# Performance work log

Hardware: AMD Instinct MI355X
Metric: run time of the kernel (lower is better)

The kernel has to match this reference:

```python
import math
import jax, jax.numpy as jnp
from jax import lax
import numpy as np

D_MODEL = 1024
BATCH = 4
SEQ = 4096
DEPTH = 4

GRID_W = 64
CTX_LEN = 256
HEAD_DIM = 64
A_HEADS = 4
A_KV_HEADS = 2
B_HEADS = 4
B_QK_DIM = HEAD_DIM // 2
C_HEADS = 4
NA_KH = 8
NA_KW = 16
S5_GROUPS = 16
S5_GROUP_CH = 16
S5_STATE = 64
S5_DT_MIN = 1e-3
S5_DT_MAX = 1e-1

A_WIDTH = A_HEADS * HEAD_DIM
A_KV_WIDTH = A_KV_HEADS * HEAD_DIM
B_WIDTH = B_HEADS * HEAD_DIM
C_WIDTH = C_HEADS * HEAD_DIM
S5_WIDTH = S5_GROUPS * S5_GROUP_CH
MIX_WIDTH = A_WIDTH + B_WIDTH + C_WIDTH + S5_WIDTH
IN_SIZES = (A_WIDTH, A_KV_WIDTH, A_KV_WIDTH, A_WIDTH,
            B_WIDTH, B_WIDTH, B_WIDTH, B_WIDTH,
            C_WIDTH, C_WIDTH, C_WIDTH, C_WIDTH,
            S5_WIDTH, S5_WIDTH)
IN_WIDTH = sum(IN_SIZES)
IN_SPLITS = tuple(int(s) for s in np.cumsum(IN_SIZES)[:-1])

Q_BLOCK = 128
ROPE_BASE = 10000.0
RMS_EPS = 1e-6
LN_EPS = 1e-5
DEEPNORM_ALPHA = (2 * DEPTH) ** 0.25
DEEPNORM_BETA = (8 * DEPTH) ** -0.25


def rms_norm(x, g):
    xf = x.astype(jnp.float32)
    y = xf * lax.rsqrt(jnp.mean(xf * xf, axis=-1, keepdims=True) + RMS_EPS)
    return (y * g).astype(x.dtype)


def layer_norm(x, g, b):
    xf = x.astype(jnp.float32)
    mu = jnp.mean(xf, axis=-1, keepdims=True)
    var = jnp.mean(jnp.square(xf - mu), axis=-1, keepdims=True)
    return ((xf - mu) * lax.rsqrt(var + LN_EPS) * g + b).astype(x.dtype)


def softmax32(s):
    return jax.nn.softmax(s.astype(jnp.float32), axis=-1)


def rope_1d(x, pos):
    half = x.shape[-1] // 2
    inv = ROPE_BASE ** (-jnp.arange(half, dtype=jnp.float32) / half)
    ang = pos.astype(jnp.float32)[:, None] * inv
    cos, sin = jnp.cos(ang).astype(x.dtype), jnp.sin(ang).astype(x.dtype)
    x1, x2 = x[..., :half], x[..., half:]
    return jnp.concatenate([x1 * cos - x2 * sin, x1 * sin + x2 * cos], axis=-1)


def rope_2d(x, row, col):
    h = x.shape[-1] // 2
    return jnp.concatenate([rope_1d(x[..., :h], row), rope_1d(x[..., h:], col)], axis=-1)


def split_heads(t, n):
    b, s, _ = t.shape
    return t.reshape(b, s, n, -1).transpose(0, 2, 1, 3)


def merge_heads(t):
    b, n, s, d = t.shape
    return t.transpose(0, 2, 1, 3).reshape(b, s, n * d)


def sweep_query_blocks(fn, qs):
    def to_blocks(q):
        qb = q.reshape(q.shape[:-2] + (q.shape[-2] // Q_BLOCK, Q_BLOCK, q.shape[-1]))
        return jnp.moveaxis(qb, -3, 0)
    out = lax.map(fn, tuple(to_blocks(q) for q in qs))
    out = jnp.moveaxis(out, 0, -3)
    return out.reshape(out.shape[:-3] + (-1, out.shape[-1]))


def attend(q, k, v, scale):
    p = softmax32(jnp.einsum('bkrqd,bktd->bkrqt', q, k) * scale).astype(v.dtype)
    return jnp.einsum('bkrqt,bktd->bkrqd', p, v)


def gqa_mixer(q_l, k_l, v_l, q_c, k_c, v_c, qn_g, kn_g, row, col, need_ctx):
    rep = A_HEADS // A_KV_HEADS
    scale = HEAD_DIM ** -0.5
    q = rope_2d(rms_norm(split_heads(q_l, A_HEADS), qn_g), row, col)
    k = rope_2d(rms_norm(split_heads(k_l, A_KV_HEADS), kn_g), row, col)
    v = split_heads(v_l, A_KV_HEADS)
    kc = rms_norm(split_heads(k_c, A_KV_HEADS), kn_g)
    vc = split_heads(v_c, A_KV_HEADS)
    k_all = jnp.concatenate([k, kc], axis=2)
    v_all = jnp.concatenate([v, vc], axis=2)

    def group(t):
        b, _, s, d = t.shape
        return t.reshape(b, A_KV_HEADS, rep, s, d)

    def ungroup(o):
        return o.reshape(o.shape[0], A_HEADS, o.shape[3], o.shape[4])

    o = sweep_query_blocks(lambda qs: attend(qs[0], k_all, v_all, scale), (group(q),))
    y_lat = merge_heads(ungroup(o))
    y_ctx = None
    if need_ctx:
        qc = group(rms_norm(split_heads(q_c, A_HEADS), qn_g))
        y_ctx = merge_heads(ungroup(attend(qc, kc, vc, scale)))
    return y_lat, y_ctx


def diff_attend(q1, q2, k1, k2, v, lam, scale):
    p1 = softmax32(jnp.einsum('bhqd,bhtd->bhqt', q1, k1) * scale)
    p2 = softmax32(jnp.einsum('bhqd,bhtd->bhqt', q2, k2) * scale)
    return jnp.einsum('bhqt,bhtd->bhqd', (p1 - lam * p2).astype(v.dtype), v)


def diff_mixer(q_l, k_l, v_l, q_c, k_c, v_c, lq1, lk1, lq2, lk2, subln_g, lam_init, row, col, need_ctx):
    scale = B_QK_DIM ** -0.5
    f32 = jnp.float32
    q = split_heads(q_l, B_HEADS)
    k = split_heads(k_l, B_HEADS)
    v = split_heads(v_l, B_HEADS)
    q1, q2 = rope_2d(q[..., :B_QK_DIM], row, col), rope_2d(q[..., B_QK_DIM:], row, col)
    k1, k2 = rope_2d(k[..., :B_QK_DIM], row, col), rope_2d(k[..., B_QK_DIM:], row, col)
    qc = split_heads(q_c, B_HEADS)
    kc = split_heads(k_c, B_HEADS)
    vc = split_heads(v_c, B_HEADS)
    kc1, kc2 = kc[..., :B_QK_DIM], kc[..., B_QK_DIM:]
    k1_all = jnp.concatenate([k1, kc1], axis=2)
    k2_all = jnp.concatenate([k2, kc2], axis=2)
    v_all = jnp.concatenate([v, vc], axis=2)
    lam = (jnp.exp(jnp.sum(lq1.astype(f32) * lk1.astype(f32)))
           - jnp.exp(jnp.sum(lq2.astype(f32) * lk2.astype(f32))) + lam_init)

    def post(o):
        return merge_heads(rms_norm(o, subln_g) * (1.0 - lam_init))

    o = sweep_query_blocks(
        lambda qs: diff_attend(qs[0], qs[1], k1_all, k2_all, v_all, lam, scale), (q1, q2))
    y_lat = post(o)
    y_ctx = None
    if need_ctx:
        y_ctx = post(diff_attend(qc[..., :B_QK_DIM], qc[..., B_QK_DIM:], kc1, kc2, vc, lam, scale))
    return y_lat, y_ctx


def na_mixer(q_l, k_l, v_l, q_c, k_c, v_c, rpb, need_ctx):
    bsz, seq, _ = q_l.shape
    rows = seq // GRID_W
    kh = min(NA_KH, rows)
    scale = HEAD_DIM ** -0.5
    q = split_heads(q_l, C_HEADS)
    k = split_heads(k_l, C_HEADS)
    v = split_heads(v_l, C_HEADS)
    kc = split_heads(k_c, C_HEADS)
    vc = split_heads(v_c, C_HEADS)

    def grid(t):
        return t.reshape(t.shape[0], t.shape[1], rows, GRID_W, t.shape[-1])

    qg, kg, vg = grid(q), grid(k), grid(v)
    wcol = jnp.arange(GRID_W)
    col_start = jnp.clip(wcol - NA_KW // 2, 0, GRID_W - NA_KW)
    col_idx = col_start[:, None] + jnp.arange(NA_KW)[None, :]
    dc_idx = col_idx - wcol[:, None] + (NA_KW - 1)

    def row_fn(args):
        r, q_row = args
        rs = jnp.clip(r - kh // 2, 0, rows - kh)
        k_win = lax.dynamic_slice_in_dim(kg, rs, kh, axis=2)[:, :, :, col_idx]
        v_win = lax.dynamic_slice_in_dim(vg, rs, kh, axis=2)[:, :, :, col_idx]
        dr_idx = rs + jnp.arange(kh) - r + (NA_KH - 1)
        bias = rpb[:, dr_idx[None, :, None], dc_idx[:, None, :]]
        s_win = jnp.einsum('bhwd,bhiwjd->bhwij', q_row, k_win) * scale + bias
        s_ctx = jnp.einsum('bhwd,bhtd->bhwt', q_row, kc) * scale
        b_, h_, w_ = s_win.shape[:3]
        p = softmax32(jnp.concatenate([s_win.reshape(b_, h_, w_, kh * NA_KW), s_ctx], axis=-1)).astype(v.dtype)
        p_win = p[..., :kh * NA_KW].reshape(b_, h_, w_, kh, NA_KW)
        p_ctx = p[..., kh * NA_KW:]
        return (jnp.einsum('bhwij,bhiwjd->bhwd', p_win, v_win)
                + jnp.einsum('bhwt,bhtd->bhwd', p_ctx, vc))

    out = lax.map(row_fn, (jnp.arange(rows), jnp.moveaxis(qg, 2, 0)))
    out = jnp.moveaxis(out, 0, 2).reshape(q.shape)
    y_lat = merge_heads(out)
    y_ctx = None
    if need_ctx:
        y_ctx = merge_heads(attend(split_heads(q_c, C_HEADS)[:, :, None], kc, vc, scale)[:, :, 0])
    return y_lat, y_ctx


def s5_discretise(a_re, a_im, log_dt, b_re, b_im):
    f32 = jnp.float32
    lam = lax.complex(a_re.astype(f32), a_im.astype(f32))
    dt = jnp.exp(log_dt.astype(f32))[:, None]
    lam_bar = jnp.exp(lam * dt)
    b = lax.complex(b_re.astype(f32), b_im.astype(f32))
    b_bar = ((lam_bar - 1.0) / lam)[..., None] * b
    return lam_bar, b_bar


def _ssm_combine(e1, e2):
    a1, b1 = e1
    a2, b2 = e2
    return a1 * a2, a2 * b1 + b2


def s5_scan(u, lam_bar, b_bar, h0, reverse):
    bu = jnp.einsum('gpc,blgc->blgp', b_bar, u.astype(jnp.complex64))
    if reverse:
        bu = jnp.flip(bu, axis=1)
    if h0 is not None:
        bu = bu.at[:, 0].add(lam_bar * h0)
    a = jnp.broadcast_to(lam_bar, bu.shape)
    _, h = lax.associative_scan(_ssm_combine, (a, bu), axis=1)
    h_last = h[:, -1]
    if reverse:
        h = jnp.flip(h, axis=1)
    return h, h_last


def s5_mixer(u_l, u_c, a_re, a_im, log_dt, b_re, b_im, c_re, c_im, d_skip, w_glu, need_ctx):
    f32 = jnp.float32

    def to_groups(u):
        return u.reshape(u.shape[0], u.shape[1], S5_GROUPS, S5_GROUP_CH)

    ug, ucg = to_groups(u_l), to_groups(u_c)
    disc_f = s5_discretise(a_re[0], a_im[0], log_dt[0], b_re[0], b_im[0])
    disc_b = s5_discretise(a_re[1], a_im[1], log_dt[1], b_re[1], b_im[1])
    c_f = lax.complex(c_re[0].astype(f32), c_im[0].astype(f32))
    c_b = lax.complex(c_re[1].astype(f32), c_im[1].astype(f32))

    def readout(h_f, h_b, u):
        y = (jnp.einsum('gcp,blgp->blgc', c_f, h_f).real
             + jnp.einsum('gcp,blgp->blgc', c_b, h_b).real)
        y = y.reshape(u.shape).astype(u.dtype) + d_skip * u
        z = jax.nn.gelu(y) @ w_glu
        z_val, z_gate = jnp.split(z, 2, axis=-1)
        return z_val * jax.nn.sigmoid(z_gate)

    hc_f, hf_last = s5_scan(ucg, disc_f[0], disc_f[1], None, False)
    hc_b, hb_last = s5_scan(ucg, disc_b[0], disc_b[1], None, True)
    hl_f, _ = s5_scan(ug, disc_f[0], disc_f[1], hf_last, False)
    hl_b, _ = s5_scan(ug, disc_b[0], disc_b[1], hb_last, True)
    y_lat = readout(hl_f, hl_b, u_l)
    y_ctx = readout(hc_f, hc_b, u_c) if need_ctx else None
    return y_lat, y_ctx

# ... rest of the reference not shown
```

## Files before the change

### kernel.hip

```cpp
#include <hip/hip_runtime.h>
#include <hip/hip_cooperative_groups.h>
#include <cstdint>
#include <cstdio>
#include <math.h>
namespace cg = cooperative_groups;

constexpr int D = 1024, NB = 4, S = 4096, NL = 4, GW = 64, CT = 256;
constexpr int T = S + CT;
constexpr int MT = NB * T;
constexpr int NP = 3328;
constexpr int AQ = 0, AK = 256, AV = 384, AG = 512, BQ = 768, BK = 1024, BV = 1280, BG = 1536, CQ = 1792, CK = 2048, CV = 2304, CG = 2560, DU = 2816, DG = 3072;
constexpr float RMS_EPS = 1e-6f, LN_EPS = 1e-5f;
constexpr float ALPHA = 1.681792830507429f;
constexpr float LOG2E = 1.4426950408889634f;
constexpr float C2A = 0.125f * LOG2E;
constexpr float C2B = 0.17677669529663687f * LOG2E;
constexpr int NCH = T / 64;
constexpr int NWAVES = 8, NTHR = 512;

typedef unsigned short bf16_t;
typedef float f32x4 __attribute__((ext_vector_type(4)));
typedef unsigned u32x4 __attribute__((ext_vector_type(4)));
typedef unsigned u32x2 __attribute__((ext_vector_type(2)));
#define LAS __attribute__((address_space(3)))
// ... 598 lines not shown
            PW pw, pw2; float f = 1.f, f2 = 1.f; bool resc = false;
            {
                f32x16 p0 = f32x16{}, p1 = f32x16{};
#pragma unroll
                for (int d0 = 0; d0 < 2; ++d0) {
                    const bf16x8 b0 = *(const LAS bf16x8*)(kp + d0 * 2048), b1 = *(const LAS bf16x8*)(kp + d0 * 2048 + 512);
                    p0 = ATT_MFMA(b0, qr[d0], p0); p1 = ATT_MFMA(b1, qr[d0], p1);
                }
                const float rm = rowmax(p0, p1);
                if (!started) mhat = rm;
                else if (__any(rm - mhat > THR)) { const float mn = __builtin_fmaxf(mhat, rm); f = __builtin_amdgcn_exp2f(mhat - mn); mhat = mn; l_reg *= f; resc = true; }
#pragma unroll
                for (int r = 0; r < 16; ++r) { p0[r] = __builtin_amdgcn_exp2f(p0[r] - mhat); p1[r] = __builtin_amdgcn_exp2f(p1[r] - mhat); }
                l_reg += rowsum(p0, p1);
                packp(pw, p0, p1);
            }
            {
                f32x16 q0 = f32x16{}, q1 = f32x16{};
#pragma unroll
                for (int d0 = 2; d0 < 4; ++d0) {
                    const bf16x8 b0 = *(const LAS bf16x8*)(kp + d0 * 2048), b1 = *(const LAS bf16x8*)(kp + d0 * 2048 + 512);
                    q0 = ATT_MFMA(b0, qr[d0], q0); q1 = ATT_MFMA(b1, qr[d0], q1);
                }
                const float rm = rowmax(q0, q1);
                if (!started) mhat2 = rm;
                else if (__any(rm - mhat2 > THR)) { const float mn = __builtin_fmaxf(mhat2, rm); f2 = __builtin_amdgcn_exp2f(mhat2 - mn); mhat2 = mn; l_reg2 *= f2; resc = true; }
#pragma unroll
                for (int r = 0; r < 16; ++r) { q0[r] = __builtin_amdgcn_exp2f(q0[r] - mhat2); q1[r] = __builtin_amdgcn_exp2f(q1[r] - mhat2); }
                l_reg2 += rowsum(q0, q1);
                packp(pw2, q0, q1);
            }
            if (resc) {
                if (hi == 0) { wsf[r32] = f; wsf[32 + r32] = f2; }
#pragma unroll
                for (int d_ = 0; d_ < 2; ++d_)
#pragma unroll
                    for (int r = 0; r < 16; ++r) { o[d_][r] *= wsf[crow(r, hi)]; o2[d_][r] *= wsf[32 + crow(r, hi)]; }
            }
            started = true;
#pragma unroll
            for (int d0 = 0; d0 < 2; ++d0) {
                bf16x8 vf[4]; vfrags(vf, vb, d0);
#pragma unroll
                for (int ks = 0; ks < 4; ++ks) { o[d0] = ATT_MFMA(__builtin_bit_cast(bf16x8, pw.w[ks]), vf[ks], o[d0]); o2[d0] = ATT_MFMA(__builtin_bit_cast(bf16x8, pw2.w[ks]), vf[ks], o2[d0]); }
            }
        }
    }
    { auto rr = __builtin_amdgcn_permlane32_swap(__float_as_uint(l_reg), __float_as_uint(l_reg), false, false); l_reg = __uint_as_float(rr[0]) + __uint_as_float(rr[1]); }
    if (VAR == 1) { auto rr = __builtin_amdgcn_permlane32_swap(__float_as_uint(l_reg2), __float_as_uint(l_reg2), false, false); l_reg2 = __uint_as_float(rr[0]) + __uint_as_float(rr[1]); }
    if (hi == 0) { wsf[r32] = 1.f / l_reg; if (VAR == 1) wsf[32 + r32] = lc.lam / l_reg2; }
#pragma unroll
    for (int r = 0; r < 16; ++r) {
        const int orow = crow(r, hi); const float a1 = wsf[orow];
        if (VAR == 1) { const float a2 = wsf[32 + orow]; ost[orow * 64 + r32] = o[0][r] * a1 - o2[0][r] * a2; ost[orow * 64 + 32 + r32] = o[1][r] * a1 - o2[1][r] * a2; }
        else { ost[orow * 64 + r32] = o[0][r] * a1; ost[orow * 64 + 32 + r32] = o[1][r] * a1; }
    }
    asm volatile("s_waitcnt lgkmcnt(0)" ::: "memory");
    const size_t mrow0 = rowb + u.qrow0 + wid * 32;
#pragma unroll
    for (int i = 0; i < 4; ++i) {
        const int row = i * 8 + (lane >> 3), ch = lane & 7;
        const f32x4 x0 = *(const LAS f32x4*)(ost + row * 64 + ch * 8), x1 = *(const LAS f32x4*)(ost + row * 64 + ch * 8 + 4);
        float v[8] = {x0[0], x0[1], x0[2], x0[3], x1[0], x1[1], x1[2], x1[3]};
        if (VAR == 1) {
            float ss = 0.f;
#pragma unroll
            for (int e = 0; e < 8; ++e) ss += v[e] * v[e];
            ss += __shfl_xor(ss, 1); ss += __shfl_xor(ss, 2); ss += __shfl_xor(ss, 4);
            const float rs = rsqrtf(ss * (1.f / 64.f) + RMS_EPS) * lc.one_m_lam_init;
            const f32x4 g0 = *(const f32x4*)(p.subln_g + lc.l * 64 + ch * 8), g1 = *(const f32x4*)(p.subln_g + lc.l * 64 + ch * 8 + 4);
            const float gg[8] = {g0[0], g0[1], g0[2], g0[3], g1[0], g1[1], g1[2], g1[3]};
#pragma unroll
            for (int e = 0; e < 8; ++e) v[e] *= rs * gg[e];
        }
        const u32x4 gt = *(const u32x4*)(p.P + (mrow0 + row) * NP + GOFF + u.h * 64 + ch * 8);
        u32x4 w;
#pragma unroll
        for (int e = 0; e < 4; ++e) { const float ga = __uint_as_float(gt[e] << 16), gb = __uint_as_float(gt[e] & 0xffff0000u); w[e] = cvtpk(v[2 * e] * ga, v[2 * e + 1] * gb); }
        *(u32x4*)(p.A + (mrow0 + row) * D + YOFF + u.h * 64 + ch * 8) = w;
    }
    asm volatile("s_waitcnt lgkmcnt(0)\n\ts_barrier" ::: "memory");
#undef ATT_TROW
#undef ATT_DMA
}

__device__ __forceinline__ void attn_phase(const Params& p, int l, LAS unsigned char* lds, int v, int G, int tid_in) {
    float d1 = 0.f, d2 = 0.f;
    for (int i = 0; i < 32; ++i) { d1 += p.lq1[l * 32 + i] * p.lk1[l * 32 + i]; d2 += p.lq2[l * 32 + i] * p.lk2[l * 32 + i]; }
    const float lam_init = 0.8f - 0.6f * expf(-0.3f * (float)l);
    LayerConst lc{l, expf(d1) - expf(d2) + lam_init, 1.f - lam_init};
    const bool need_ctx = l < NL - 1;
    for (int uidx = v; uidx < 256; uidx += G) {
        { UnitDesc u; u.var = 0; u.b = uidx >> 6; u.kvh = (uidx >> 5) & 1; u.h = u.kvh * 2 + ((uidx >> 4) & 1); u.qrow0 = (uidx & 15) * 256; u.f0 = 0; u.n0 = 68; u.f1 = 0; u.n1 = 0; attn_unit<0>(p, u, lc, lds, tid_in); }
        { UnitDesc u; u.var = 1; u.b = uidx >> 6; u.h = (uidx >> 4) & 3; u.kvh = u.h; u.qrow0 = (uidx & 15) * 256; u.f0 = 0; u.n0 = 68; u.f1 = 0; u.n1 = 0; attn_unit<1>(p, u, lc, lds, tid_in); }
        { UnitDesc u; u.var = 2; u.b = uidx >> 6; u.h = (uidx >> 4) & 3; u.kvh = u.h; const int qb = uidx & 15; u.qrow0 = qb * 256;
          const int ra = min(max(4 * qb - 4, 0), 56), rb = min(max(4 * qb + 3 - 4, 0), 56) + 8; u.f0 = 64; u.n0 = 4; u.f1 = ra; u.n1 = rb - ra; attn_unit<2>(p, u, lc, lds, tid_in); }
    }
    if (need_ctx) {
        for (int uidx = v; uidx < 48; uidx += G) {
            const int var = uidx >> 4, b = (uidx >> 2) & 3, h = uidx & 3;
            UnitDesc u; u.var = var; u.b = b; u.h = h; u.kvh = var == 0 ? (h >> 1) : h; u.qrow0 = S; u.f0 = 64; u.n0 = 4; u.f1 = 0; u.n1 = 0;
            if (var == 0) attn_unit<0>(p, u, lc, lds, tid_in); else if (var == 1) attn_unit<1>(p, u, lc, lds, tid_in); else attn_unit<2>(p, u, lc, lds, tid_in);
        }
    }
}
}
namespace s5m {
typedef short bf16x8 __attribute__((ext_vector_type(8)));
constexpr int NCK = T / 16;
constexpr int TT_SZ = 31 * 256, E_SZ = 2 * 128 * 256, F_SZ = 2 * 256 * 128;
#define S5_MFMA(a, b, c) __builtin_amdgcn_mfma_f32_16x16x32_bf16(a, b, c, 0, 0, 0)
__device__ __forceinline__ void build_a(const Params& p, int gw, int ngw, int lane) {
    for (int it = gw * 64 + lane; it < NL * 2 * 16 * 64; it += ngw * 64) {
        const size_t ip = (size_t)it; const int ig = it >> 6;
        float* dsc = p.disc + ip * 34;
        const double ar = p.a_re[ip], ai = p.a_im[ip], dt = exp((double)p.log_dt[ig]);
        const double e = exp(ar * dt), lr = e * cos(ai * dt), li = e * sin(ai * dt);
        const double nr = lr - 1.0, ni = li, den = ar * ar + ai * ai; const double cr = (nr * ar + ni * ai) / den, ci = (ni * ar - nr * ai) / den;
        dsc[0] = (float)lr; dsc[1] = (float)li;
        for (int c = 0; c < 16; ++c) { const double br = p.b_re[ip * 16 + c], bi = p.b_im[ip * 16 + c]; dsc[2 + c] = (float)(cr * br - ci * bi); dsc[18 + c] = (float)(cr * bi + ci * br); }
        double pr = 1.0, pi = 0.0; float* lp = p.lampow + ip * 34;
        for (int k = 0; k <= 16; ++k) { lp[2 * k] = (float)pr; lp[2 * k + 1] = (float)pi; if (k < 16) { const double tr = pr * lr - pi * li, ti = pr * li + pi * lr; pr = tr; pi = ti; } }
        const double a_r = pr, a_i = pi; double qr = pr, qi = pi; float* ap = p.apow + ip * 32;
        for (int j = 1; j <= 16; ++j) { ap[2 * (j - 1)] = (float)qr; ap[2 * (j - 1) + 1] = (float)qi; const double tr = qr * a_r - qi * a_i, ti = qr * a_i + qi * a_r; qr = tr; qi = ti; }
    }
}
__device__ __forceinline__ void build_b(const Params& p, int gw, int ngw, int lane) {
    constexpr int NE = NL * 16 * 2 * 128 * 32;
    for (int it = gw * 64 + lane; it < NE; it += ngw * 64) {
        {
            const int half = it & 1, s = (it >> 1) & 15, row = (it >> 5) & 127, dir = (it >> 12) & 1, lg = it >> 13, g = lg & 15, l = lg >> 4;
            const int part = row & 1, st = row >> 1; const size_t ip = (size_t)((l * 2 + dir) * 16 + g) * 64 + st;
            const int k = dir == 0 ? 15 - s : s; const float wr = p.lampow[ip * 34 + 2 * k], wi = p.lampow[ip * 34 + 2 * k + 1];
            float v[8];
#pragma unroll
            for (int c = 0; c < 8; ++c) { const float br = p.disc[ip * 34 + 2 + half * 8 + c], bi = p.disc[ip * 34 + 18 + half * 8 + c]; v[c] = part == 0 ? wr * br - wi * bi : wr * bi + wi * br; }
            u32x4 o; o.x = pk2(v[0], v[1]); o.y = pk2(v[2], v[3]); o.z = pk2(v[4], v[5]); o.w = pk2(v[6], v[7]);
            *(u32x4*)(p.Etab + (size_t)it * 8) = o;
        }
        {
            const int k8 = it & 15, row = (it >> 4) & 255, dir = (it >> 12) & 1, lg = it >> 13, g = lg & 15, l = lg >> 4;
            const int st0 = k8 * 4, t = row >> 4, c = row & 15; const size_t ig = (size_t)((l * 2 + dir) * 16 + g);
            const int k = dir == 0 ? t + 1 : 16 - t;
            float v[8];
#pragma unroll
            for (int j = 0; j < 4; ++j) {
                const size_t ip = ig * 64 + st0 + j; const float wr = p.lampow[ip * 34 + 2 * k], wi = p.lampow[ip * 34 + 2 * k + 1];
                const float cr = p.c_re[(ig * 16 + c) * 64 + st0 + j], ci = p.c_im[(ig * 16 + c) * 64 + st0 + j];
                v[2 * j] = cr * wr - ci * wi; v[2 * j + 1] = -(cr * wi + ci * wr);
            }
            u32x4 o; o.x = pk2(v[0], v[1]); o.y = pk2(v[2], v[3]); o.z = pk2(v[4], v[5]); o.w = pk2(v[6], v[7]);
            *(u32x4*)(p.Ftab + (size_t)it * 8) = o;
        }
    }
    for (int it = gw * 64 + lane; it < NL * 16 * 31 * 256; it += ngw * 64) {
        const int cc = it & 15, c = (it >> 4) & 15, ti = (it >> 8) % 31, lg = it / (31 * 256), g = lg & 15, l = lg >> 4;
        float acc = 0.f;
        for (int dir = 0; dir < 2; ++dir) {
            if ((dir == 0 && ti < 15) || (dir == 1 && ti > 15)) continue;
            const int tau = dir == 0 ? ti - 15 : 15 - ti;
            const size_t ig = (size_t)((l * 2 + dir) * 16 + g);
            const float* cre = p.c_re + (ig * 16 + c) * 64; const float* cim = p.c_im + (ig * 16 + c) * 64;
            for (int st = 0; st < 64; ++st) {
                const size_t ip = ig * 64 + st;
                const float wr = p.lampow[ip * 34 + 2 * tau], wi = p.lampow[ip * 34 + 2 * tau + 1];
                const float br = p.disc[ip * 34 + 2 + cc], bi = p.disc[ip * 34 + 18 + cc];
                const float xr = wr * br - wi * bi, xi = wr * bi + wi * br;
                acc += cre[st] * xr - cim[st] * xi;
            }
        }
        p.Ttab[(size_t)it] = f2bf(acc);
    }
}
constexpr int L_HIN = 0, L_UT = NCK * 512, L_S5END = L_UT + 2 * 8192;
template <int CTRL> __device__ __forceinline__ float dppf(float x) { return __int_as_float(__builtin_amdgcn_update_dpp(0, __float_as_int(x), CTRL, 0xf, 0xf, true)); }
template <int CTRL> __device__ __forceinline__ void hs_stage(f32x4& X, float a0r, float a0i, float a1r, float a1i) {
    const float y0 = dppf<CTRL>(X[0]), y1 = dppf<CTRL>(X[1]), y2 = dppf<CTRL>(X[2]), y3 = dppf<CTRL>(X[3]);
    X[0] += a0r * y0 - a0i * y1; X[1] += a0r * y1 + a0i * y0; X[2] += a1r * y2 - a1i * y3; X[3] += a1r * y3 + a1i * y2;
}
template <int DIR> __device__ __forceinline__ void scan_tile(f32x4& X, f32x4& Cin, const float (&a1)[2][2], const float (&apos)[2][2], int lane, int nn) {
    constexpr int B = DIR == 0 ? 0x110 : 0x100;
    float p0r = a1[0][0], p0i = a1[0][1], p1r = a1[1][0], p1i = a1[1][1];
    hs_stage<B + 1>(X, p0r, p0i, p1r, p1i);
    { const float t0 = p0r * p0r - p0i * p0i, t1 = 2.f * p0r * p0i, t2 = p1r * p1r - p1i * p1i, t3 = 2.f * p1r * p1i; p0r = t0; p0i = t1; p1r = t2; p1i = t3; }
    hs_stage<B + 2>(X, p0r, p0i, p1r, p1i);
    { const float t0 = p0r * p0r - p0i * p0i, t1 = 2.f * p0r * p0i, t2 = p1r * p1r - p1i * p1i, t3 = 2.f * p1r * p1i; p0r = t0; p0i = t1; p1r = t2; p1i = t3; }
    hs_stage<B + 4>(X, p0r, p0i, p1r, p1i);
    { const float t0 = p0r * p0r - p0i * p0i, t1 = 2.f * p0r * p0i, t2 = p1r * p1r - p1i * p1i, t3 = 2.f * p1r * p1i; p0r = t0; p0i = t1; p1r = t2; p1i = t3; }
    hs_stage<B + 8>(X, p0r, p0i, p1r, p1i);
    f32x4 Tt;
    Tt[0] = X[0] + apos[0][0] * Cin[0] - apos[0][1] * Cin[1]; Tt[1] = X[1] + apos[0][0] * Cin[1] + apos[0][1] * Cin[0];
    Tt[2] = X[2] + apos[1][0] * Cin[2] - apos[1][1] * Cin[3]; Tt[3] = X[3] + apos[1][0] * Cin[3] + apos[1][1] * Cin[2];
    f32x4 Ex; const bool first = DIR == 0 ? nn == 0 : nn == 15;
#pragma unroll
    for (int i = 0; i < 4; ++i) { const float sh = dppf<B + 1>(Tt[i]); Ex[i] = first ? Cin[i] : sh; }
    const int src = DIR == 0 ? ((lane & 48) | 15) : (lane & 48);
#pragma unroll
    for (int i = 0; i < 4; ++i) Cin[i] = __shfl(Tt[i], src);
    X = Ex;
}
__device__ __forceinline__ void unit(const Params& p, int l, int b, int g, LAS unsigned char* lds, int tid_in) {
    const int tid = opaque_v(tid_in), lane = tid & 63, wave = __builtin_amdgcn_readfirstlane(tid >> 6), nn = lane & 15, kg = lane >> 4;
    const size_t rowb = (size_t)b * T;
    LAS unsigned char* HIN = lds + L_HIN; LAS unsigned char* UT = lds + L_UT;
    const int sj = tid >> 5, sq = tid & 31;
    const bf16_t* usrc = p.P + (rowb + sj * 16 + (sq >> 1)) * NP + DU + g * 16 + (sq & 1) * 8;
    const int udst = sj * 512 + ((sq ^ sj) * 16);
#define S5_ULOAD(cb) (*(const u32x4*)(usrc + (size_t)(cb) * 256 * NP))
#define S5_UWRITE(cb, r) (*(LAS u32x4*)(UT + ((cb) & 1) * 8192 + udst) = (r))
#define S5_UFRAG(cb, kb) (*(const LAS bf16x8*)(UT + ((cb) & 1) * 8192 + nn * 512 + ((((2 * (kb) + (kg >> 1)) * 2 + (kg & 1)) ^ nn) * 16)))
    const int kbase = 32 * wave + 4 * kg;
#define S5_SHADDR(cb, rb) (HIN + ((cb) * 16 + nn) * 512 + ((((kbase + 16 * (rb)) >> 3) ^ nn) * 16) + ((kbase + 16 * (rb)) & 7) * 2)
    {
        const bf16_t* E = p.Etab + (size_t)(l * 16 + g) * E_SZ;
        bf16x8 af[2][8];
#pragma unroll
        for (int rb = 0; rb < 2; ++rb)
#pragma unroll
            for (int kb = 0; kb < 8; ++kb) af[rb][kb] = *(const bf16x8*)(E + (size_t)(wave * 32 + rb * 16 + nn) * 256 + kb * 32 + kg * 8);
        u32x4 r1, r2;
        { const u32x4 r0 = S5_ULOAD(0); r1 = S5_ULOAD(1); S5_UWRITE(0, r0); } __syncthreads();
#pragma unroll 1
        for (int cb = 0; cb < 17; ++cb) {
            if (cb + 2 < 17) r2 = S5_ULOAD(cb + 2);
            f32x4 a0 = {0.f, 0.f, 0.f, 0.f}, a1 = {0.f, 0.f, 0.f, 0.f};
#pragma unroll
            for (int kb = 0; kb < 8; ++kb) { const bf16x8 bfr = S5_UFRAG(cb, kb); a0 = S5_MFMA(af[0][kb], bfr, a0); a1 = S5_MFMA(af[1][kb], bfr, a1); }
            { u32x2 w; w.x = pk2(a0[0], a0[1]); w.y = pk2(a0[2], a0[3]); *(LAS u32x2*)S5_SHADDR(cb, 0) = w; w.x = pk2(a1[0], a1[1]); w.y = pk2(a1[2], a1[3]); *(LAS u32x2*)S5_SHADDR(cb, 1) = w; }
            if (cb + 1 < 17) S5_UWRITE(cb + 1, r1);
            __syncthreads();
            r1 = r2;
        }
    }
    {
        const int dir = wave >> 2;
        float ap[2][2][2], apos[2][2][2];
#pragma unroll
        for (int rb = 0; rb < 2; ++rb)
#pragma unroll
            for (int j = 0; j < 2; ++j) {
                const int st = 16 * (wave & 3) + 8 * rb + 2 * kg + j; const float* t = p.apow + ((size_t)((l * 2 + dir) * 16 + g) * 64 + st) * 32;
                ap[rb][j][0] = t[0]; ap[rb][j][1] = t[1];
                const int e = dir == 0 ? nn : 15 - nn; apos[rb][j][0] = t[2 * e]; apos[rb][j][1] = t[2 * e + 1];
            }
        f32x4 C0 = {0.f, 0.f, 0.f, 0.f}, C1 = {0.f, 0.f, 0.f, 0.f};
#pragma unroll 1
        for (int i = 0; i < 17; ++i) {
            const int cb = i == 0 ? 16 : (dir == 0 ? i - 1 : 16 - i);
            LAS u32x2* q0 = (LAS u32x2*)S5_SHADDR(cb, 0); LAS u32x2* q1 = (LAS u32x2*)S5_SHADDR(cb, 1);
            const u32x2 s0 = *q0, s1 = *q1;
            f32x4 x0 = {__uint_as_float(s0.x << 16), __uint_as_float(s0.x & 0xffff0000u), __uint_as_float(s0.y << 16), __uint_as_float(s0.y & 0xffff0000u)};
            f32x4 x1 = {__uint_as_float(s1.x << 16), __uint_as_float(s1.x & 0xffff0000u), __uint_as_float(s1.y << 16), __uint_as_float(s1.y & 0xffff0000u)};
            if (dir == 0) { scan_tile<0>(x0, C0, ap[0], apos[0], lane, nn); scan_tile<0>(x1, C1, ap[1], apos[1], lane, nn); }
            else { scan_tile<1>(x0, C0, ap[0], apos[0], lane, nn); scan_tile<1>(x1, C1, ap[1], apos[1], lane, nn); }
            u32x2 w; w.x = pk2(x0[0], x0[1]); w.y = pk2(x0[2], x0[3]); *q0 = w; w.x = pk2(x1[0], x1[1]); w.y = pk2(x1[2], x1[3]); *q1 = w;
        }
    }
    __syncthreads();
    {
        const bf16_t* Tt = p.Ttab + (size_t)(l * 16 + g) * TT_SZ; const bf16_t* F = p.Ftab + (size_t)(l * 16 + g) * F_SZ;
        bf16x8 at[2][8], afq[2][8];
#pragma unroll
        for (int rb = 0; rb < 2; ++rb) {
            const int t = wave * 2 + rb;
#pragma unroll
            for (int kb = 0; kb < 8; ++kb) {
                const int s = 2 * kb + (kg >> 1), half = kg & 1, ti = t - s + 15;
                at[rb][kb] = *(const bf16x8*)(Tt + (size_t)(ti * 16 + nn) * 16 + half * 8);
                afq[rb][kb] = *(const bf16x8*)(F + (size_t)((kb >> 2) * 256 + t * 16 + nn) * 128 + (kb & 3) * 32 + kg * 8);
            }
        }
        const float* dsk = p.s5_d + l * 256 + g * 16 + kg * 4;
        const float d0 = dsk[0], d1 = dsk[1], d2 = dsk[2], d3 = dsk[3];
        u32x4 r0 = S5_ULOAD(0), r1 = S5_ULOAD(1), r2 = S5_ULOAD(2);
        S5_UWRITE(0, r0); __syncthreads();
#pragma unroll
        for (int cb = 0; cb < 17; ++cb) {
            if (cb + 3 < 17) r0 = S5_ULOAD(cb + 3);
            const int n = cb * 16 + nn;
            f32x4 a0 = {0.f, 0.f, 0.f, 0.f}, a1 = {0.f, 0.f, 0.f, 0.f};
#pragma unroll
            for (int kb = 0; kb < 8; ++kb) { const bf16x8 bfr = S5_UFRAG(cb, kb); a0 = S5_MFMA(at[0][kb], bfr, a0); a1 = S5_MFMA(at[1][kb], bfr, a1); }
#pragma unroll
            for (int kb = 0; kb < 8; ++kb) { const bf16x8 hf = *(const LAS bf16x8*)(HIN + n * 512 + (((kb * 4 + kg) ^ nn) * 16)); a0 = S5_MFMA(afq[0][kb], hf, a0); a1 = S5_MFMA(afq[1][kb], hf, a1); }
#pragma unroll
            for (int rb = 0; rb < 2; ++rb) {
                const int t = wave * 2 + rb; const f32x4 a = rb == 0 ? a0 : a1;
                const u32x2 uu = *(const LAS u32x2*)(UT + (cb & 1) * 8192 + nn * 512 + (((t * 2 + (kg >> 1)) ^ nn) * 16) + (kg & 1) * 8);
                const float u0 = __uint_as_float(uu.x << 16), u1 = __uint_as_float(uu.x & 0xffff0000u), u2 = __uint_as_float(uu.y << 16), u3 = __uint_as_float(uu.y & 0xffff0000u);
                u32x2 w; w.x = pk2(gelu_tanh(a[0] + d0 * u0), gelu_tanh(a[1] + d1 * u1)); w.y = pk2(gelu_tanh(a[2] + d2 * u2), gelu_tanh(a[3] + d3 * u3));
                *(u32x2*)(p.ys5 + (rowb + n * 16 + t) * 256 + g * 16 + kg * 4) = w;
            }
            if (cb + 1 < 17) S5_UWRITE(cb + 1, r1);
            __syncthreads();
            r1 = r2; r2 = r0;
        }
    }
#undef S5_ULOAD
#undef S5_UWRITE
#undef S5_UFRAG
#undef S5_SHADDR
}
}
constexpr int LDS_BYTES = 155648;
__device__ __forceinline__ void ph_inproj(const Params& p, int l, LAS unsigned char* lds, int G, int bx, int tid) {
    pg8::Gemm g{p.A, p.Win_t + (size_t)l * NP * D, MT, NP, D}; pg8::StaticOrder So; So.init(MT, NP, G, bx);
    pg8::EpiInProj E{p.P, p.tabA, p.tabB, p.qn_g + l * 64, p.kn_g + l * 64};
    pg8::gemm_phase<pg8::EpiInProj, pg8::StaticOrder, true, true>(lds, g, So, E, tid);
}
__device__ __forceinline__ void ph_outproj(const Params& p, int l, LAS unsigned char* lds, int G, int bx, int tid) {
    const int M = l == NL - 1 ? MT : MT;
    pg8::Gemm g{p.A, p.Wout_t + (size_t)l * D * D, M, D, D}; pg8::StaticOrder So; So.init(M, D, G, bx);
    pg8::EpiOutProj E{p.xl, p.xc, p.mod + (size_t)l * 5 * 3 * D};
    pg8::gemm_phase<pg8::EpiOutProj, pg8::StaticOrder, true, true>(lds, g, So, E, tid);
}
__device__ __forceinline__ void ph_glu(const Params& p, int l, LAS unsigned char* lds, int G, int bx, int tid) {
    pg8::Gemm g{p.ys5, p.Wglu_t + (size_t)l * 512 * 256, MT, 512, 256}; pg8::StaticOrder So; So.init(MT, 512, G, bx);
    pg8::EpiGlu E{p.A, p.P};
    pg8::gemm_phase<pg8::EpiGlu, pg8::StaticOrder, true, true>(lds, g, So, E, tid);
}
struct Ctx { int tid, lane, wave, G, bx, gw, ngw, v; };
__device__ __forceinline__ Ctx make_ctx(int wave0) {
    Ctx c; c.wave = opaque_s(wave0); c.lane = (int)__builtin_amdgcn_mbcnt_hi(~0u, __builtin_amdgcn_mbcnt_lo(~0u, (unsigned)opaque_v(0))); c.tid = c.wave * 64 + c.lane;
    c.G = opaque_s((int)gridDim.x); c.bx = opaque_s((int)blockIdx.x); c.gw = c.bx * NWAVES + c.wave; c.ngw = c.G * NWAVES;
    c.v = (c.G % 8 == 0) ? (c.bx % 8) * (c.G / 8) + (c.bx / 8) : c.bx;
    return c;
}
#define GRID_SYNC() cg::this_grid().sync()
__global__ void __launch_bounds__(NTHR, 2) mega(KArgs ka) {
    extern __shared__ __attribute__((aligned(16))) unsigned char lds_raw[];
    LAS unsigned char* lds = (LAS unsigned char*)lds_raw;
    const int wave0 = __builtin_amdgcn_readfirstlane((int)threadIdx.x >> 6);
    { const Params pp = make_params(ka, true);
      { const Ctx c = make_ctx(wave0); phase_prologue(pp, ka, lds, c.gw, c.ngw, c.wave, c.lane); s5m::build_a(pp, c.gw, c.ngw, c.lane); }
      GRID_SYNC();
      { const Ctx c = make_ctx(wave0); s5m::build_b(pp, c.gw, c.ngw, c.lane); phase_rows(pp, -1, 0, c.gw, c.ngw, c.lane); } }
    GRID_SYNC();
#pragma nounroll
    for (int l = 0; l < NL; ++l) {
        { const Ctx c = make_ctx(wave0); const Params p = make_params(ka, false); ph_inproj(p, l, lds, c.G, c.bx, c.tid); }
        GRID_SYNC();
        { const Ctx c = make_ctx(wave0); const Params p = make_params(ka, false); att::attn_phase(p, l, lds, c.v, c.G, c.tid); }
        { const Ctx c = make_ctx(wave0); const Params p = make_params(ka, false); for (int u = c.v; u < NB * 16; u += c.G) s5m::unit(p, l, u >> 4, u & 15, lds, c.tid); }
        GRID_SYNC();
        { const Ctx c = make_ctx(wave0); const Params p = make_params(ka, false); ph_glu(p, l, lds, c.G, c.bx, c.tid); }
        GRID_SYNC();
        { const Ctx c = make_ctx(wave0); const Params p = make_params(ka, false); ph_outproj(p, l, lds, c.G, c.bx, c.tid); }
        GRID_SYNC();
        { const Ctx c = make_ctx(wave0); const Params p = make_params(ka, false); phase_rows(p, l, l + 1, c.gw, c.ngw, c.lane); }
        if (l + 1 < NL) GRID_SYNC();
    }
}

extern "C" void kernel_launch(void* const* d_in, const int* in_sizes, int n_in, void* d_out, int out_size, void* d_ws, size_t ws_size, hipStream_t stream) {
    static int grid = 0;
    if (grid == 0) {
        int dev = 0, cus = 0, per_cu = 0;
        (void)hipGetDevice(&dev); (void)hipDeviceGetAttribute(&cus, hipDeviceAttributeMultiprocessorCount, dev);
        (void)hipFuncSetAttribute((const void*)mega, hipFuncAttributeMaxDynamicSharedMemorySize, LDS_BYTES);
        if (hipOccupancyMaxActiveBlocksPerMultiprocessor(&per_cu, (const void*)mega, NTHR, LDS_BYTES) != hipSuccess || per_cu < 1) { per_cu = 1; (void)hipGetLastError(); }
        if (per_cu > 1) per_cu = 1;
        grid = (cus > 0 ? cus : 256) * per_cu;
    }
    KArgs ka{};
    for (int i = 0; i < 27; ++i) ka.in[i] = (const float*)d_in[i];
    ka.out = (float*)d_out; ka.ws = (unsigned char*)d_ws;
    if (O_END > ws_size) { fprintf(stderr, "kernel_launch: workspace too small: need %zu have %zu\n", (size_t)O_END, ws_size); return; }
    void* args[] = {&ka};
    hipError_t e = hipLaunchCooperativeKernel((const void*)mega, dim3(grid), dim3(NTHR), args, LDS_BYTES, stream);
    if (e != hipSuccess) fprintf(stderr, "cooperative launch failed: %s (grid %d)\n", hipGetErrorString(e), grid);
}
```

Measured before the change: 3.195 ms.

## Replace cooperative grid sync with hierarchical per-XCD atomic barrier

Swaps cg::this_grid().sync() for a two-level barrier: workgroups first arrive on a counter for their own XCD, then one leader per XCD arrives on a top-level counter, and completion is broadcast back through per-XCD generation words. Each block's XCD id is read from a hardware register, per-XCD counts are discovered once at startup and cached in LDS, and a memset clears the control region before launch. The aim is to cut cross-die atomic traffic and barrier latency across the roughly ten grid syncs per layer. In exchange it adds spin timeouts and more complex memory-ordering logic, plus an extra memset launch.

```diff
diff --git a/kernel.hip b/kernel.hip
--- a/kernel.hip
+++ b/kernel.hip
@@ -924,7 +924,65 @@
 #undef S5_SHADDR
 }
 }
-constexpr int LDS_BYTES = 155648;
+#define XB_TMO      128
+#define XB_XCNT(j)  (256  + 64 * (j))
+#define XB_XSUB(j)  (1280 + 64 * (j))
+#define XB_XGEN(j)  (2304 + 64 * (j))
+#define XB_TOP      3328
+#define XB_TOPGEN   3392
+#define XCD_BAR_WORDS 3456
+#define XB_SPIN_CAP (1u << 18)
+constexpr int CW_BAR = 4096;
+constexpr int CTL_ZERO_BYTES = 65536;
+__device__ __forceinline__ unsigned xb_ld(unsigned* p)              { return __hip_atomic_load(p, __ATOMIC_RELAXED, __HIP_MEMORY_SCOPE_AGENT); }
+__device__ __forceinline__ unsigned xb_add(unsigned* p, unsigned v) { return __hip_atomic_fetch_add(p, v, __ATOMIC_RELAXED, __HIP_MEMORY_SCOPE_AGENT); }
+__device__ __forceinline__ unsigned xb_xcc_id() { return (unsigned)__builtin_amdgcn_s_getreg((3 << 11) | 20) & 0xFu; }
+#define XB_SPIN(cond, bar) do { unsigned _sp = 0; while (cond) { __builtin_amdgcn_s_sleep(1); \
+    if ((++_sp & 255u) == 0u) { if (xb_ld(&(bar)[XB_TMO])) break; if (_sp > XB_SPIN_CAP) { atomicAdd(&(bar)[XB_TMO], 1u); break; } } } } while (0)
+__device__ __forceinline__ void xcd_barrier_post(unsigned* bar, bool leader) { if (leader) (void)xb_add(&bar[XB_XCNT(xb_xcc_id())], 1u); }
+__device__ __forceinline__ void xcd_barrier_complete(unsigned* bar, unsigned x, unsigned& nloc, unsigned& nx) {
+    const unsigned G = gridDim.x * gridDim.y * gridDim.z;
+    unsigned sum, cnt, mine, sp = 0u;
+    for (;;) {
+        sum = 0u; cnt = 0u; mine = 0u;
+#pragma unroll
+        for (unsigned j = 0; j < 16; ++j) { const unsigned c = xb_ld(&bar[XB_XCNT(j)]); sum += c; cnt += (c > 0u) ? 1u : 0u; mine = (j == x) ? c : mine; }
+        if (sum == G) break;
+        __builtin_amdgcn_s_sleep(1);
+        if ((++sp & 255u) == 0u) { if (xb_ld(&bar[XB_TMO])) break; if (sp > XB_SPIN_CAP) { atomicAdd(&bar[XB_TMO], 1u); break; } }
+    }
+    nloc = mine > 0u ? mine : 1u; nx = cnt > 0u ? cnt : 1u;
+}
+__device__ __forceinline__ void xcd_barrier(unsigned* bar, volatile LAS unsigned* st, bool leader) {
+    asm volatile("s_waitcnt vmcnt(0)" ::: "memory");
+    __syncthreads();
+    if (leader) {
+        const unsigned x = xb_xcc_id();
+        __builtin_amdgcn_s_waitcnt(0);
+        unsigned nloc = st[0], nx = st[1];
+        if (nloc == 0u) { xcd_barrier_complete(bar, x, nloc, nx); st[0] = nloc; st[1] = nx; }
+        const unsigned old = xb_add(&bar[XB_XSUB(x)], 1u);
+        const unsigned gen = old / nloc;
+        if (old + 1u == (gen + 1u) * nloc) {
+            __builtin_amdgcn_fence(__ATOMIC_RELEASE, "agent");
+            asm volatile("s_waitcnt vmcnt(0)" ::: "memory");
+            const unsigned og = xb_add(&bar[XB_TOP], 1u);
+            const unsigned tg = og / nx;
+            if (og + 1u == (tg + 1u) * nx) xb_add(&bar[XB_TOPGEN], 1u);
+            else XB_SPIN(xb_ld(&bar[XB_TOPGEN]) == tg, bar);
+            __builtin_amdgcn_fence(__ATOMIC_ACQUIRE, "agent");
+            xb_add(&bar[XB_XGEN(x)], 1u);
+            asm volatile("s_waitcnt vmcnt(0)" ::: "memory");
+        } else {
+            XB_SPIN(xb_ld(&bar[XB_XGEN(x)]) == gen, bar);
+            __builtin_amdgcn_fence(__ATOMIC_ACQUIRE, "agent");
+            asm volatile("s_waitcnt vmcnt(0)" ::: "memory");
+        }
+    }
+    __syncthreads();
+}
+constexpr int LDS_MISC = 155648;
+constexpr int LDS_BYTES = 155648 + 256;
 __device__ __forceinline__ void ph_inproj(const Params& p, int l, LAS unsigned char* lds, int G, int bx, int tid) {
     pg8::Gemm g{p.A, p.Win_t + (size_t)l * NP * D, MT, NP, D}; pg8::StaticOrder So; So.init(MT, NP, G, bx);
     pg8::EpiInProj E{p.P, p.tabA, p.tabB, p.qn_g + l * 64, p.kn_g + l * 64};
@@ -948,14 +1006,17 @@
     c.v = (c.G % 8 == 0) ? (c.bx % 8) * (c.G / 8) + (c.bx / 8) : c.bx;
     return c;
 }
-#define GRID_SYNC() cg::this_grid().sync()
+#define GRID_SYNC() do { const Ctx cb_ = make_ctx(wave0); xcd_barrier((unsigned*)(opaque_p(ka.ws) + O_CTL) + CW_BAR, (volatile LAS unsigned*)(lds + LDS_MISC), cb_.tid == 0); } while (0)
 __global__ void __launch_bounds__(NTHR, 2) mega(KArgs ka) {
     extern __shared__ __attribute__((aligned(16))) unsigned char lds_raw[];
     LAS unsigned char* lds = (LAS unsigned char*)lds_raw;
     const int wave0 = __builtin_amdgcn_readfirstlane((int)threadIdx.x >> 6);
+    if (threadIdx.x < 64) ((LAS unsigned*)(lds + LDS_MISC))[threadIdx.x] = 0u;
+    __syncthreads();
+    xcd_barrier_post((unsigned*)(ka.ws + O_CTL) + CW_BAR, threadIdx.x == 0);
     { const Params pp = make_params(ka, true);
       { const Ctx c = make_ctx(wave0); phase_prologue(pp, ka, lds, c.gw, c.ngw, c.wave, c.lane); s5m::build_a(pp, c.gw, c.ngw, c.lane); }
-      GRID_SYNC();
+      cg::this_grid().sync();
       { const Ctx c = make_ctx(wave0); s5m::build_b(pp, c.gw, c.ngw, c.lane); phase_rows(pp, -1, 0, c.gw, c.ngw, c.lane); } }
     GRID_SYNC();
 #pragma nounroll
@@ -988,6 +1049,7 @@
     for (int i = 0; i < 27; ++i) ka.in[i] = (const float*)d_in[i];
     ka.out = (float*)d_out; ka.ws = (unsigned char*)d_ws;
     if (O_END > ws_size) { fprintf(stderr, "kernel_launch: workspace too small: need %zu have %zu\n", (size_t)O_END, ws_size); return; }
+    (void)hipMemsetAsync((unsigned char*)d_ws + O_CTL, 0, CTL_ZERO_BYTES, stream);
     void* args[] = {&ka};
     hipError_t e = hipLaunchCooperativeKernel((const void*)mega, dim3(grid), dim3(NTHR), args, LDS_BYTES, stream);
     if (e != hipSuccess) fprintf(stderr, "cooperative launch failed: %s (grid %d)\n", hipGetErrorString(e), grid);
```

Result: faster. 2.841 ms (-11.1%).
